# Optimization experiments

Hardware: AMD Instinct MI355X
Metric: run time of the kernel (lower is better)

## Reference

```python
"""One layer of a bidirectional hybrid encoder trunk (Hymba-style parallel head groups).

Layer (pre-RMSNorm residual, three sub-layers):
  1. hybrid mixer: h = RMSNorm(x); one combined input projection h @ w_in whose columns are split into
     [RG-LRU x-branch | RG-LRU gate branch | MLA q-latent | MLA kv-latent | MLA shared rope key].
     Group A: bidirectional RG-LRU (forward: causal width-4 depthwise conv + forward scan; backward:
     anti-causal width-4 conv + reverse scan; separate params per direction; directions summed) gated by GeLU.
     Group B: multi-head latent attention (low-rank q / kv, decoupled shared rotary key), QK-norm,
     full bidirectional softmax attention swept over 128-query blocks.
     Each group output is RMS-normalised, concatenated over groups, one output projection.
  2. memory cross-attention: 4 heads from RMSNorm(x) into RMSNorm(mem) (256 tokens), QK-norm, no rotary.
  3. ConvFFN: SwiGLU MLP with a centred width-3 depthwise conv between up-projection and activation.
Inputs: x (BATCH, SEQ, D_MODEL) f32, mem (BATCH, 256, D_MODEL) f32, positions (BATCH, SEQ) int32,
plus per-layer parameters stacked along a leading DEPTH axis. Output: (BATCH, SEQ, D_MODEL).
"""
import jax, jax.numpy as jnp
from jax import lax

D_MODEL = 1024
BATCH = 2
SEQ = 8192
DEPTH = 1

MEM_LEN = 256
EPS = 1e-6
LRU_WIDTH = 512
LRU_BLOCKS = 8
LRU_BLOCK = LRU_WIDTH // LRU_BLOCKS
CONV_WIDTH = 4
LRU_C = 8.0
MLA_HEADS = 8
QK_NOPE = 64
QK_ROPE = 32
QK_HEAD = QK_NOPE + QK_ROPE
V_DIM = 64
Q_LORA = 256
KV_LORA = 128
MLA_WIDTH = MLA_HEADS * V_DIM
ROPE_THETA = 10000.0
Q_BLOCK = 128
MIX_WIDTH = LRU_WIDTH + MLA_WIDTH
OFF_Y = LRU_WIDTH
OFF_CQ = 2 * LRU_WIDTH
OFF_CKV = OFF_CQ + Q_LORA
OFF_KR = OFF_CKV + KV_LORA
IN_COLS = OFF_KR + QK_ROPE
MEM_HEADS = 4
MEM_HEAD_DIM = 128
MEM_WIDTH = MEM_HEADS * MEM_HEAD_DIM
D_FF = 2816
FFN_CONV = 3


def rms_norm(x, g):
    xf = x.astype(jnp.float32)
    y = xf * lax.rsqrt(jnp.mean(xf * xf, axis=-1, keepdims=True) + EPS)
    return (y * g.astype(jnp.float32)).astype(x.dtype)


def depthwise_conv(x, w, b, left, right):
    S = x.shape[1]
    xp = jnp.pad(x, ((0, 0), (left, right), (0, 0)))
    out = xp[:, 0:S] * w[0] + b
    for k in range(1, w.shape[0]):
        out = out + xp[:, k:k + S] * w[k]
    return out


def rope_tables(positions):
    inv = ROPE_THETA ** (-jnp.arange(0, QK_ROPE, 2, dtype=jnp.float32) / QK_ROPE)
    ang = positions.astype(jnp.float32)[..., None] * inv
    return jnp.cos(ang), jnp.sin(ang)


def apply_rope(t, cos, sin):
    half = QK_ROPE // 2
    c = cos[:, :, None, :].astype(t.dtype)
    s = sin[:, :, None, :].astype(t.dtype)
    t1, t2 = t[..., :half], t[..., half:]
    return jnp.concatenate([t1 * c - t2 * s, t1 * s + t2 * c], axis=-1)


def block_diag(x, w):
    B_, S_, _ = x.shape
    xb = x.reshape(B_, S_, LRU_BLOCKS, LRU_BLOCK)
    return jnp.einsum('bsnc,ncd->bsnd', xb, w).reshape(B_, S_, LRU_WIDTH)


def rg_lru(x, w_a, b_a, w_i, b_i, lam, reverse):
    r = jax.nn.sigmoid((block_diag(x, w_a) + b_a).astype(jnp.float32))
    i = jax.nn.sigmoid((block_diag(x, w_i) + b_i).astype(jnp.float32))
    log_a = -LRU_C * r * jax.nn.softplus(-lam.astype(jnp.float32))
    a = jnp.exp(log_a)
    mult = jnp.sqrt(-jnp.expm1(2.0 * log_a))
    b = mult * (i * x.astype(jnp.float32))

    def combine(lhs, rhs):
        a_l, b_l = lhs
        a_r, b_r = rhs
        return a_l * a_r, a_r * b_l + b_r

    _, h = lax.associative_scan(combine, (a, b), reverse=reverse, axis=1)
    return h


def mla_attention(proj, cos, sin, q_a_norm, w_uq, kv_a_norm, w_ukv, q_norm, k_norm):
    B_, S_, _ = proj.shape
    c_q = rms_norm(proj[..., OFF_CQ:OFF_CKV], q_a_norm)
    c_kv = rms_norm(proj[..., OFF_CKV:OFF_KR], kv_a_norm)
    k_rope = proj[..., OFF_KR:IN_COLS]
    q = (c_q @ w_uq).reshape(B_, S_, MLA_HEADS, QK_HEAD)
    kv = (c_kv @ w_ukv).reshape(B_, S_, MLA_HEADS, QK_NOPE + V_DIM)
    k_nope, v = kv[..., :QK_NOPE], kv[..., QK_NOPE:]
    k_rope_h = jnp.broadcast_to(k_rope[:, :, None, :], (B_, S_, MLA_HEADS, QK_ROPE))
    k = jnp.concatenate([k_nope, k_rope_h], axis=-1)
    q = rms_norm(q, q_norm)
    k = rms_norm(k, k_norm)
    q = jnp.concatenate([q[..., :QK_NOPE], apply_rope(q[..., QK_NOPE:], cos, sin)], axis=-1)
    k = jnp.concatenate([k[..., :QK_NOPE], apply_rope(k[..., QK_NOPE:], cos, sin)], axis=-1)
    scale = QK_HEAD ** -0.5
    kh = k.transpose(0, 2, 1, 3)
    vh = v.transpose(0, 2, 1, 3)
    nb = S_ // Q_BLOCK
    qb = q.transpose(0, 2, 1, 3).reshape(B_, MLA_HEADS, nb, Q_BLOCK, QK_HEAD).transpose(2, 0, 1, 3, 4)

    def attend(q_blk):
        s = jnp.einsum('bhqd,bhkd->bhqk', q_blk, kh).astype(jnp.float32) * scale
        p = jax.nn.softmax(s, axis=-1)
        return jnp.einsum('bhqk,bhkd->bhqd', p.astype(vh.dtype), vh)

    o = lax.map(attend, qb)
    return o.transpose(1, 0, 3, 2, 4).reshape(B_, S_, MLA_WIDTH)


def memory_cross_attention(h, mem_n, w_q, w_kv, q_norm, k_norm, w_o):
    B_, S_, _ = h.shape
    M = mem_n.shape[1]
    q = (h @ w_q).reshape(B_, S_, MEM_HEADS, MEM_HEAD_DIM)
    kv = mem_n @ w_kv
    k = kv[..., :MEM_WIDTH].reshape(B_, M, MEM_HEADS, MEM_HEAD_DIM)
    v = kv[..., MEM_WIDTH:].reshape(B_, M, MEM_HEADS, MEM_HEAD_DIM)
    q = rms_norm(q, q_norm)
    k = rms_norm(k, k_norm)
    s = jnp.einsum('bqhd,bkhd->bhqk', q, k).astype(jnp.float32) * (MEM_HEAD_DIM ** -0.5)
    p = jax.nn.softmax(s, axis=-1)
    o = jnp.einsum('bhqk,bkhd->bqhd', p.astype(v.dtype), v).reshape(B_, S_, MEM_WIDTH)
    return o @ w_o


def hybrid_layer(x, mem, cos, sin, attn_norm, w_in, lru_conv_w, lru_conv_b, lru_w_a, lru_b_a,
                 lru_w_i, lru_b_i, lru_lambda, q_a_norm, w_uq, kv_a_norm, w_ukv, mla_q_norm,
                 mla_k_norm, lru_out_norm, mla_out_norm, w_out, mem_attn_norm, mem_norm, w_mem_q,
                 w_mem_kv, mem_q_norm, mem_k_norm, w_mem_o, ffn_norm, w_up, ffn_conv_w, ffn_conv_b,
                 w_down):
    h = rms_norm(x, attn_norm)
    proj = h @ w_in
    xr = proj[..., :OFF_Y]
    yg = proj[..., OFF_Y:OFF_CQ]
    xf = depthwise_conv(xr, lru_conv_w[0], lru_conv_b[0], CONV_WIDTH - 1, 0)
    xb = depthwise_conv(xr, lru_conv_w[1], lru_conv_b[1], 0, CONV_WIDTH - 1)
    hf = rg_lru(xf, lru_w_a[0], lru_b_a[0], lru_w_i[0], lru_b_i[0], lru_lambda[0], False)
    hb = rg_lru(xb, lru_w_a[1], lru_b_a[1], lru_w_i[1], lru_b_i[1], lru_lambda[1], True)
    lru_out = (hf + hb).astype(x.dtype) * jax.nn.gelu(yg)
    mla_out = mla_attention(proj, cos, sin, q_a_norm, w_uq, kv_a_norm, w_ukv, mla_q_norm, mla_k_norm)
    mixed = jnp.concatenate([rms_norm(lru_out, lru_out_norm), rms_norm(mla_out, mla_out_norm)], axis=-1)
    x = x + mixed @ w_out
    x = x + memory_cross_attention(rms_norm(x, mem_attn_norm), rms_norm(mem, mem_norm),
                                   w_mem_q, w_mem_kv, mem_q_norm, mem_k_norm, w_mem_o)
    gu = rms_norm(x, ffn_norm) @ w_up
    gu = depthwise_conv(gu, ffn_conv_w, ffn_conv_b, FFN_CONV // 2, FFN_CONV // 2)
    g, u = gu[..., :D_FF], gu[..., D_FF:]
    x = x + (jax.nn.silu(g) * u) @ w_down
    return x


def setup_inputs(seed: int = 0) -> dict:
    key = jax.random.key(seed)
    ks = iter(jax.random.split(key, 40))
    f32 = jnp.float32

    def w(shape, fan_in):
        return jax.random.normal(next(ks), (DEPTH,) + shape, f32) * (fan_in ** -0.5)

    def gain(shape):
        return 1.0 + 0.05 * jax.random.normal(next(ks), (DEPTH,) + shape, f32)

    def bias(shape):
        return 0.01 * jax.random.normal(next(ks), (DEPTH,) + shape, f32)

    x = jax.random.normal(next(ks), (BATCH, SEQ, D_MODEL), f32)
    mem = jax.random.normal(next(ks), (BATCH, MEM_LEN, D_MODEL), f32)
    positions = jnp.broadcast_to(jnp.arange(SEQ, dtype=jnp.int32)[None, :], (BATCH, SEQ))
    u = jax.random.uniform(next(ks), (DEPTH, 2, LRU_WIDTH), f32, 0.9, 0.999)
    s = u ** (1.0 / LRU_C)
    lru_lambda = jnp.log(s) - jnp.log1p(-s)
    return {
        "x": x,
        "mem": mem,
        "positions": positions,
        "attn_norm": gain((D_MODEL,)),
        "w_in": w((D_MODEL, IN_COLS), D_MODEL),
        "lru_conv_w": w((2, CONV_WIDTH, LRU_WIDTH), CONV_WIDTH),
        "lru_conv_b": bias((2, LRU_WIDTH)),
        "lru_w_a": w((2, LRU_BLOCKS, LRU_BLOCK, LRU_BLOCK), LRU_BLOCK),
        "lru_b_a": bias((2, LRU_WIDTH)),
        "lru_w_i": w((2, LRU_BLOCKS, LRU_BLOCK, LRU_BLOCK), LRU_BLOCK),
        "lru_b_i": bias((2, LRU_WIDTH)),
        "lru_lambda": lru_lambda,
        "q_a_norm": gain((Q_LORA,)),
        "w_uq": w((Q_LORA, MLA_HEADS * QK_HEAD), Q_LORA),
        "kv_a_norm": gain((KV_LORA,)),
        "w_ukv": w((KV_LORA, MLA_HEADS * (QK_NOPE + V_DIM)), KV_LORA),
        "mla_q_norm": gain((QK_HEAD,)),
        "mla_k_norm": gain((QK_HEAD,)),
        "lru_out_norm": gain((LRU_WIDTH,)),
        "mla_out_norm": gain((MLA_WIDTH,)),
        "w_out": w((MIX_WIDTH, D_MODEL), MIX_WIDTH),
        "mem_attn_norm": gain((D_MODEL,)),
        "mem_norm": gain((D_MODEL,)),
        "w_mem_q": w((D_MODEL, MEM_WIDTH), D_MODEL),
        "w_mem_kv": w((D_MODEL, 2 * MEM_WIDTH), D_MODEL),
        "mem_q_norm": gain((MEM_HEAD_DIM,)),
        "mem_k_norm": gain((MEM_HEAD_DIM,)),
        "w_mem_o": w((MEM_WIDTH, D_MODEL), MEM_WIDTH),
        "ffn_norm": gain((D_MODEL,)),
        "w_up": w((D_MODEL, 2 * D_FF), D_MODEL),
        "ffn_conv_w": w((FFN_CONV, 2 * D_FF), FFN_CONV),
        "ffn_conv_b": bias((2 * D_FF,)),
        "w_down": w((D_FF, D_MODEL), D_FF),
    }


def reference(x, mem, positions, attn_norm, w_in, lru_conv_w, lru_conv_b, lru_w_a, lru_b_a,
              lru_w_i, lru_b_i, lru_lambda, q_a_norm, w_uq, kv_a_norm, w_ukv, mla_q_norm,
              mla_k_norm, lru_out_norm, mla_out_norm, w_out, mem_attn_norm, mem_norm, w_mem_q,
              w_mem_kv, mem_q_norm, mem_k_norm, w_mem_o, ffn_norm, w_up, ffn_conv_w, ffn_conv_b,
              w_down):
    cos, sin = rope_tables(positions)
    for l in range(DEPTH):
        x = hybrid_layer(x, mem, cos, sin, attn_norm[l], w_in[l], lru_conv_w[l], lru_conv_b[l],
                         lru_w_a[l], lru_b_a[l], lru_w_i[l], lru_b_i[l], lru_lambda[l],
                         q_a_norm[l], w_uq[l], kv_a_norm[l], w_ukv[l], mla_q_norm[l],
                         mla_k_norm[l], lru_out_norm[l], mla_out_norm[l], w_out[l],
                         mem_attn_norm[l], mem_norm[l], w_mem_q[l], w_mem_kv[l], mem_q_norm[l],
                         mem_k_norm[l], w_mem_o[l], ffn_norm[l], w_up[l], ffn_conv_w[l],
                         ffn_conv_b[l], w_down[l])
    return x
```

## Files before the change

kernel.hip:

```cpp
#include <hip/hip_runtime.h>
#include <hip/hip_cooperative_groups.h>
#include <cstdio>
#include <cstdint>
namespace cg = cooperative_groups;

#ifndef FAST_GEMM
#define FAST_GEMM 1
#endif
#ifndef FAST_ATTN
#define FAST_ATTN 1
#endif

namespace pg8 {
#define PG8_LAS __attribute__((address_space(3)))
typedef unsigned short bf16_t;
typedef short bf16x8 __attribute__((ext_vector_type(8)));
typedef float f32x4 __attribute__((ext_vector_type(4)));
typedef unsigned u32x4 __attribute__((ext_vector_type(4)));
constexpr int BM = 256, BK = 64, HALF = 128, HTB = HALF * BK * 2  , STAGE_BYTES = 8 * HTB, NXCD = 8, WGM = 8;

__host__ __device__ __forceinline__ int lds_byte(int r, int c) { const int st = (r >> 4) * 2 + (c >> 5), rr = r & 15, cc = c & 31, ob = rr * 64 + cc * 2; return st * 1024 + (ob ^ (((ob >> 9) & 1) << 5)); }
__host__ __device__ __forceinline__ void stage_rc(int b, int& R, int& C) { const int st = b / 1024, sb = b % 1024, swz = sb ^ (((sb >> 9) & 1) << 5); R = (st >> 1) * 16 + swz / 64; C = (st & 1) * 32 + (swz % 64) / 2; }
__host__ __device__ __forceinline__ int perm32(int rho) { const int n = rho >> 4, i = rho & 15; return 8 * (i >> 2) + 4 * n + (i & 3); }

// ... 221 lines not shown
    const bf16_t* xc; const float* b_a; const float* b_i; const float* c8t; unsigned* G; int T;
    __device__ __forceinline__ void operator()(const f32x4 (&acc)[2][2][4][2], const Unit& u, int wr, int wc, int fr, int fq) const {
        const int d = u.job, row0 = u.pm * 256 + wr * 64 + fr, ch0 = u.pn * 128 + wc * 32 + 4 * fq;
#pragma unroll
        for (int n = 0; n < 2; ++n) { const int ch = d * 512 + ch0 + n * 16; const f32x4 ba = *(const f32x4*)(b_a + ch), bi = *(const f32x4*)(b_i + ch), c8 = *(const f32x4*)(c8t + ch);
#pragma unroll
            for (int ai = 0; ai < 2; ++ai)
#pragma unroll
                for (int m = 0; m < 4; ++m) { const int row = row0 + ai * 128 + m * 16;
                    const size_t off = ((size_t)d * T + row) * 512 + ch0 + n * 16; const u32x2 xw = *(const u32x2*)(xc + off);
                    const float xv[4] = {bflo(xw.x), bfhi(xw.x), bflo(xw.y), bfhi(xw.y)}; const f32x4 pa = acc[ai][0][m][n] + ba, pi = acc[ai][1][m][n] + bi; u32x4 o;
#pragma unroll
                    for (int e = 0; e < 4; ++e) { const float r = 1.0f / (1.0f + __expf(-pa[e])), ig = 1.0f / (1.0f + __expf(-pi[e])); const float la = r * c8[e];
                        const float x2 = 2.0f * la; const float om = (x2 > -0.02f) ? -(x2 + 0.5f * x2 * x2 + x2 * x2 * x2 * (1.0f / 6.0f)) : 1.0f - __expf(x2);
                        o[e] = cvt_pk_bf16(la, sqrtf(fmaxf(om, 0.f)) * ig * xv[e]); }
                    *(u32x4*)(G + off) = o; asm volatile("" ::: "memory"); } }
    }
};
}

namespace att {
using pg8::bf16_t;
using bf16x8 = __attribute__((ext_vector_type(8))) short;
using s16x4  = __attribute__((ext_vector_type(4))) short;
using f32x16 = __attribute__((ext_vector_type(16))) float;
using u32x4  = __attribute__((ext_vector_type(4))) unsigned;
constexpr int NW = 8, QBLK = 32, KVBLK = 64;
constexpr size_t SHM_V = KVBLK * 128 * 2, SHM_K = KVBLK * 128 * 2, SHM_ATTN = 2 * SHM_V + 2 * SHM_K + NW * 64 * 4;
constexpr float THR = 8.f;
#define KSWZ(row, colB) ((row) * 256 + ((colB) ^ (((row) & 7) << 4)))
#define SBAR() __builtin_amdgcn_sched_barrier(0)
__device__ __forceinline__ int crow(int r, int hi) { return (r & 3) + 8 * (r >> 2) + 4 * hi; }
__device__ __forceinline__ unsigned cvtpk(float lo, float hi) { unsigned r; asm volatile("v_cvt_pk_bf16_f32 %0, %1, %2" : "=v"(r) : "v"(lo), "v"(hi)); return r; }
__device__ __forceinline__ void partialSM(f32x16& p0, f32x16& p1, float& m_reg, float& mn, float& alpha, float C, float thr_raw) {
  float pmax = p0[0];
#pragma unroll
  for (int r = 1; r < 16; ++r) pmax = fmaxf(pmax, p0[r]);
#pragma unroll
  for (int r = 0; r < 16; ++r) pmax = fmaxf(pmax, p1[r]);
  { auto rr = __builtin_amdgcn_permlane32_swap(__float_as_uint(pmax), __float_as_uint(pmax), false, false);
    pmax = fmaxf(__uint_as_float(rr[0]), __uint_as_float(rr[1])); }
  if (__builtin_expect(__all(pmax - m_reg <= thr_raw), 1)) { mn = m_reg; alpha = 1.f; }
  else { mn = fmaxf(m_reg, pmax); alpha = __builtin_amdgcn_exp2f((m_reg - mn) * C); m_reg = mn; }
  const float mnC = -mn * C;
#pragma unroll
  for (int r = 0; r < 16; ++r) p0[r] = fmaf(p0[r], C, mnC);
#pragma unroll
  for (int r = 0; r < 16; ++r) p1[r] = fmaf(p1[r], C, mnC);
#pragma unroll
  for (int r = 0; r < 16; ++r) p0[r] = __builtin_amdgcn_exp2f(p0[r]);
}
__device__ __forceinline__ void finishSM(f32x16& p0, f32x16& p1, float alpha, float& l_reg, bf16x8& pa0, bf16x8& pa1, bf16x8& pa2, bf16x8& pa3) {
#pragma unroll
  for (int r = 0; r < 16; ++r) p1[r] = __builtin_amdgcn_exp2f(p1[r]);
  float ps = 0;
#pragma unroll
  for (int r = 0; r < 16; ++r) ps += p0[r];
#pragma unroll
  for (int r = 0; r < 16; ++r) ps += p1[r];
  { auto rr = __builtin_amdgcn_permlane32_swap(__float_as_uint(ps), __float_as_uint(ps), false, false);
    ps = __uint_as_float(rr[0]) + __uint_as_float(rr[1]); }
  l_reg = l_reg * alpha + ps;
#define PK4(P, BASE, OUT) do { unsigned a0 = cvtpk(P[BASE + 0], P[BASE + 1]), a1 = cvtpk(P[BASE + 2], P[BASE + 3]);   \
    unsigned b0 = cvtpk(P[BASE + 4], P[BASE + 5]), b1 = cvtpk(P[BASE + 6], P[BASE + 7]);                              \
    auto r0 = __builtin_amdgcn_permlane32_swap(a0, b0, false, false); auto r1 = __builtin_amdgcn_permlane32_swap(a1, b1, false, false); \
    u32x4 w = {r0[0], r1[0], r0[1], r1[1]}; OUT = *reinterpret_cast<bf16x8*>(&w); } while (0)
  PK4(p0, 0, pa0); PK4(p0, 8, pa1); PK4(p1, 0, pa2); PK4(p1, 8, pa3);
#undef PK4
}
template <int DQK> __device__ __forceinline__ void qkt(f32x16& p0, f32x16& p1, const bf16_t* Ks, const bf16x8* qr, int r32, int hi) {
  p0 = f32x16{}; p1 = f32x16{};
#pragma unroll
  for (int d0 = 0; d0 < DQK / 16; ++d0) { const int cb = (d0 * 16 + hi * 8) * 2;
    const bf16x8 b0 = *reinterpret_cast<const bf16x8*>((const char*)Ks + KSWZ(r32, cb));
    const bf16x8 b1 = *reinterpret_cast<const bf16x8*>((const char*)Ks + KSWZ(32 + r32, cb));
    p0 = __builtin_amdgcn_mfma_f32_32x32x16_bf16(b0, qr[d0], p0, 0, 0, 0);
    p1 = __builtin_amdgcn_mfma_f32_32x32x16_bf16(b1, qr[d0], p1, 0, 0, 0); }
}
__device__ __forceinline__ int v_st(int k, int c) { const int kk = (k & ~0xC) | ((k & 4) << 1) | ((k & 8) >> 1); return ((kk >> 3) * 4 + (c >> 5)) * 512 + ((kk & 7) * 32 + (c & 31)) * 2; }
__device__ __forceinline__ int v_rd_base(int lane) { return ((lane & 3) << 3) | (((lane >> 2) & 3) << 6) | (((lane >> 4) & 1) << 5) | (((lane >> 5) & 1) << 8); }
constexpr int v_rd_off(int d0, int ks, int half) { return d0 * 512 + ks * 4096 + half * 2048; }
template <int OFF> __device__ __forceinline__ s16x4 tr_read(int vb) {
  s16x4 r; asm volatile("ds_read_b64_tr_b16 %0, %1 offset:%2" : "=&v"(r) : "v"(vb), "i"(OFF) : "memory"); return r;
}
template <int D0> __device__ __forceinline__ void pv_one(f32x16& od, int vb, bf16x8 pa0, bf16x8 pa1, bf16x8 pa2, bf16x8 pa3) {
  const s16x4 l0 = tr_read<v_rd_off(D0, 0, 0)>(vb), h0 = tr_read<v_rd_off(D0, 0, 1)>(vb), l1 = tr_read<v_rd_off(D0, 1, 0)>(vb), h1 = tr_read<v_rd_off(D0, 1, 1)>(vb);
  const s16x4 l2 = tr_read<v_rd_off(D0, 2, 0)>(vb), h2 = tr_read<v_rd_off(D0, 2, 1)>(vb), l3 = tr_read<v_rd_off(D0, 3, 0)>(vb), h3 = tr_read<v_rd_off(D0, 3, 1)>(vb);
  asm volatile("s_waitcnt lgkmcnt(0)" ::: "memory"); SBAR();
#define PK(L, H) (bf16x8){L[0], L[1], L[2], L[3], H[0], H[1], H[2], H[3]}
  od = __builtin_amdgcn_mfma_f32_32x32x16_bf16(pa0, PK(l0, h0), od, 0, 0, 0);
  od = __builtin_amdgcn_mfma_f32_32x32x16_bf16(pa1, PK(l1, h1), od, 0, 0, 0);
  od = __builtin_amdgcn_mfma_f32_32x32x16_bf16(pa2, PK(l2, h2), od, 0, 0, 0);
  od = __builtin_amdgcn_mfma_f32_32x32x16_bf16(pa3, PK(l3, h3), od, 0, 0, 0);
#undef PK
}
template <int DV> __device__ __forceinline__ void pv_all(f32x16* o, int vb, bf16x8 pa0, bf16x8 pa1, bf16x8 pa2, bf16x8 pa3) {
  pv_one<0>(o[0], vb, pa0, pa1, pa2, pa3); pv_one<1>(o[1], vb, pa0, pa1, pa2, pa3);
  if constexpr (DV == 128) { pv_one<2>(o[2], vb, pa0, pa1, pa2, pa3); pv_one<3>(o[3], vb, pa0, pa1, pa2, pa3); }
}

template <int DQK, int DV, bool QNORM>
__device__ __forceinline__ void attn_unit(const bf16_t* __restrict__ Qb, int ldq, const bf16_t* __restrict__ Kh, int ldk, const bf16_t* __restrict__ Vh, int ldv,
                                          bf16_t* __restrict__ Ob, int ldo, int seq, float scale, const float* __restrict__ qgain, char* lds) {
  const int tid = threadIdx.x, wid = tid >> 6, lane = tid & 63, r32 = lane & 31, hi = lane >> 5;
  const float C = scale * 1.4426950408889634f, thr_raw = THR / scale;
  bf16_t* V_lds = (bf16_t*)lds; bf16_t* K_lds = (bf16_t*)(lds + 2 * SHM_V);
  float* ws = (float*)(lds + 2 * SHM_V + 2 * SHM_K) + wid * 64; float* li_l = ws; float* al_l = ws + 32;
  float m_reg = -1e30f, l_reg = 0; f32x16 o[DV / 32]; bf16x8 qr[DQK / 16];
#pragma unroll
  for (int d = 0; d < DV / 32; ++d) o[d] = f32x16{};
  const bf16_t* Qw = Qb + (long)(wid * QBLK + r32) * ldq + hi * 8;
#pragma unroll
  for (int d0 = 0; d0 < DQK / 16; ++d0) qr[d0] = *reinterpret_cast<const bf16x8*>(Qw + d0 * 16);
  if constexpr (QNORM) {
    float ssq = 0.f;
#pragma unroll
    for (int d0 = 0; d0 < DQK / 16; ++d0)
#pragma unroll
      for (int e = 0; e < 8; ++e) { const float v = pg8::bf2f((bf16_t)qr[d0][e]); ssq += v * v; }
    ssq += __shfl_xor(ssq, 32);
    const float rs = 1.0f / sqrtf(ssq * (1.0f / DQK) + 1e-6f);
#pragma unroll
    for (int d0 = 0; d0 < DQK / 16; ++d0) { float v[8];
#pragma unroll
      for (int e = 0; e < 8; ++e) v[e] = pg8::bf2f((bf16_t)qr[d0][e]) * rs * qgain[d0 * 16 + hi * 8 + e];
      u32x4 w = {cvtpk(v[0], v[1]), cvtpk(v[2], v[3]), cvtpk(v[4], v[5]), cvtpk(v[6], v[7])}; qr[d0] = *reinterpret_cast<bf16x8*>(&w); }
  }
  const int sr = tid >> 4, sc = (tid & 15) * 8, vst0 = v_st(sr, sc), vst1 = v_st(32 + sr, sc);
  const bool kact = sc < DQK, vact = sc < DV;
  const int vb0 = (int)(uintptr_t)V_lds + v_rd_base(lane);
  bf16x8 svs0[2], svs1[2], sks0[2], sks1[2];
#define SLOAD(i, k0) do { if (vact) { svs0[i] = *(const bf16x8*)(&Vh[(long)((k0) + sr) * ldv + sc]); svs1[i] = *(const bf16x8*)(&Vh[(long)((k0) + 32 + sr) * ldv + sc]); } \
    if (kact) { sks0[i] = *(const bf16x8*)(&Kh[(long)((k0) + sr) * ldk + sc]); sks1[i] = *(const bf16x8*)(&Kh[(long)((k0) + 32 + sr) * ldk + sc]); } } while (0)
#define SWRITE(b, i) do { if (vact) { *(bf16x8*)((char*)V_lds + (b) * SHM_V + vst0) = svs0[i]; *(bf16x8*)((char*)V_lds + (b) * SHM_V + vst1) = svs1[i]; } \
    if (kact) { const int kc = sc * 2; *(bf16x8*)((char*)K_lds + (b) * SHM_K + KSWZ(sr, kc)) = sks0[i]; *(bf16x8*)((char*)K_lds + (b) * SHM_K + KSWZ(32 + sr, kc)) = sks1[i]; } } while (0)
#define SWAIT() asm volatile("s_waitcnt vmcnt(4)" ::: "memory")
#define RESC(a) do { if (__any((a) < 1.f)) { if (hi == 0) al_l[r32] = (a); asm volatile("s_waitcnt lgkmcnt(0)" ::: "memory"); \
    _Pragma("unroll") for (int d = 0; d < DV / 32; ++d) _Pragma("unroll") for (int r = 0; r < 16; ++r) o[d][r] *= al_l[crow(r, hi)]; } } while (0)
  f32x16 pA0, pA1, pB0, pB1; float mnA, mnB, alA, alB; bf16x8 pa0, pa1, pa2, pa3; const int NT = seq / KVBLK;
  constexpr int SE = 0, SO = 1;
  SLOAD(SE, 0); asm volatile("s_waitcnt vmcnt(0)" ::: "memory"); SWRITE(0, SE); __syncthreads();
  qkt<DQK>(pA0, pA1, K_lds, qr, r32, hi); partialSM(pA0, pA1, m_reg, mnA, alA, C, thr_raw);
  SLOAD(SO, KVBLK); if (2 < NT) SLOAD(SE, 2 * KVBLK);
  SWAIT(); SWRITE(1, SO); __syncthreads();
  for (int j = 1; j + 1 < NT; j += 2) {
    SBAR(); qkt<DQK>(pB0, pB1, (bf16_t*)((char*)K_lds + SHM_K), qr, r32, hi);
    finishSM(pA0, pA1, alA, l_reg, pa0, pa1, pa2, pa3); SBAR();
    SLOAD(SO, (j + 2) * KVBLK); SBAR();
    pv_all<DV>(o, vb0, pa0, pa1, pa2, pa3); partialSM(pB0, pB1, m_reg, mnB, alB, C, thr_raw);
    __syncthreads(); SWAIT(); SWRITE(0, SE);
    RESC(alB); __syncthreads();
    SBAR(); qkt<DQK>(pA0, pA1, K_lds, qr, r32, hi);
    finishSM(pB0, pB1, alB, l_reg, pa0, pa1, pa2, pa3); SBAR();
    if (j + 3 < NT) SLOAD(SE, (j + 3) * KVBLK); SBAR();
    pv_all<DV>(o, vb0 + (int)SHM_V, pa0, pa1, pa2, pa3); partialSM(pA0, pA1, m_reg, mnA, alA, C, thr_raw);
    __syncthreads(); SWAIT(); SWRITE(1, SO);
    RESC(alA); __syncthreads();
  }
  SBAR(); qkt<DQK>(pB0, pB1, (bf16_t*)((char*)K_lds + SHM_K), qr, r32, hi);
  finishSM(pA0, pA1, alA, l_reg, pa0, pa1, pa2, pa3); SBAR();
  pv_all<DV>(o, vb0, pa0, pa1, pa2, pa3); partialSM(pB0, pB1, m_reg, mnB, alB, C, thr_raw);
  __syncthreads(); RESC(alB);
  finishSM(pB0, pB1, alB, l_reg, pa0, pa1, pa2, pa3); SBAR();
  pv_all<DV>(o, vb0 + (int)SHM_V, pa0, pa1, pa2, pa3);
  if (hi == 0) li_l[r32] = l_reg; asm volatile("s_waitcnt lgkmcnt(0)" ::: "memory");
  float rli[16];
#pragma unroll
  for (int r = 0; r < 16; ++r) rli[r] = __builtin_amdgcn_rcpf(li_l[crow(r, hi)]);
  bf16_t* Ow = Ob + (long)(wid * QBLK) * ldo;
#pragma unroll
  for (int r = 0; r < 16; ++r) { const int orow = crow(r, hi);
#pragma unroll
    for (int d0 = 0; d0 < DV / 32; ++d0) Ow[(long)orow * ldo + d0 * 32 + r32] = (bf16_t)(cvtpk(o[d0][r] * rli[r], 0.f) & 0xffffu); }
  __syncthreads();
#undef SLOAD
#undef SWRITE
#undef SWAIT
#undef RESC
}
#undef SBAR

template <int DQK, int DV, bool QNORM>
__device__ __forceinline__ void attn_unit_naive(const bf16_t* Qb, int ldq, const bf16_t* Kh, int ldk, const bf16_t* Vh, int ldv, bf16_t* Ob, int ldo, int seq, float scale, const float* qgain, char* lds) {
  const int tid = threadIdx.x; float* ql = (float*)lds;
  if (tid < 256) {
    float ssq = 0.f;
    for (int d = 0; d < DQK; ++d) { const float v = pg8::bf2f(Qb[(long)tid * ldq + d]); ssq += v * v; }
    const float rs = QNORM ? 1.0f / sqrtf(ssq * (1.0f / DQK) + 1e-6f) : 1.f;
    for (int d = 0; d < DQK; ++d) { float v = pg8::bf2f(Qb[(long)tid * ldq + d]); if (QNORM) v = pg8::bf2f((bf16_t)(cvtpk(v * rs * qgain[d], 0.f) & 0xffffu)); ql[d * 256 + tid] = v; }
    float m = -1e30f, l = 0.f; float o[DV];
#pragma unroll
    for (int d = 0; d < DV; ++d) o[d] = 0.f;
    for (int k = 0; k < seq; ++k) { float s = 0.f;
      for (int d = 0; d < DQK; ++d) s += ql[d * 256 + tid] * pg8::bf2f(Kh[(long)k * ldk + d]);
// ... 203 lines not shown
#pragma unroll
            for (int e = 0; e < 8; ++e) { of[e] = ((const float*)args.in[6])[ch + e]; ob[e] = ((const float*)args.in[6])[512 + ch + e]; }
#pragma unroll
            for (int k = 0; k < 4; ++k)
#pragma unroll
                for (int e = 0; e < 8; ++e) { of[e] += ((const float*)args.in[5])[(0 * 4 + k) * 512 + ch + e] * xs[k][e]; ob[e] += ((const float*)args.in[5])[(1 * 4 + k) * 512 + ch + e] * xs[3 + k][e]; }
            *(u32x4*)(WSP(bf16_t, WS_XC) + (size_t)row * 512 + ch) = pack8(of);
            *(u32x4*)(WSP(bf16_t, WS_XC) + ((size_t)T + row) * 512 + ch) = pack8(ob);
        }
    }
}

__device__ __forceinline__ void phase4(Ctx& c, const Args& args) {
    const int gw = c.bid * NWAVES + c.wave, NGW = c.G * NWAVES, lane = c.lane, h = lane >> 3, sub = lane & 7;
    const bf16_t* proj = WSP(bf16_t, WS_PROJ); const bf16_t* qraw = WSP(bf16_t, WS_QRAW); const bf16_t* kvraw = WSP(bf16_t, WS_KVRAW);
    bf16_t* Qn = WSP(bf16_t, WS_QN); bf16_t* Kn = WSP(bf16_t, WS_KN);
    for (int row = gw; row < T; row += NGW) {
        const float posf = (float)((const int*)args.in[2])[row]; float cs[2], sn[2];
#pragma unroll
        for (int jj = 0; jj < 2; ++jj) { const int j = 2 * sub + jj; const float inv = exp2f(-(float)j * 0.8304820237218406f);
            const float ang = posf * inv; const double rev = (double)ang * 0.15915494309189535; const float fr = (float)(rev - rint(rev));
            cs[jj] = __builtin_amdgcn_cosf(fr); sn[jj] = __builtin_amdgcn_sinf(fr); }
#pragma unroll
        for (int which = 0; which < 2; ++which) {
            const bf16_t* np = which ? kvraw + (size_t)row * 1024 + h * 128 + sub * 8 : qraw + (size_t)row * 768 + h * 96 + sub * 8;
            const bf16_t* rp = which ? proj + (size_t)row * PROJ_LD + 1408 + 2 * sub : qraw + (size_t)row * 768 + h * 96 + 64 + 2 * sub;
            const float* gain = which ? ((const float*)args.in[17]) : ((const float*)args.in[16]);
            float v[8]; unpack8(*(const u32x4*)np, v); const unsigned r1 = *(const unsigned*)rp, r2 = *(const unsigned*)(rp + 16);
            float t1[2] = {bflo(r1), bfhi(r1)}, t2[2] = {bflo(r2), bfhi(r2)};
            float s = (t1[0] * t1[0] + t1[1] * t1[1]) + (t2[0] * t2[0] + t2[1] * t2[1]);
#pragma unroll
            for (int e = 0; e < 8; ++e) s += v[e] * v[e];
            s += __shfl_xor(s, 1); s += __shfl_xor(s, 2); s += __shfl_xor(s, 4);
            const float rs = 1.0f / sqrtf(s * (1.0f / 96.0f) + EPS);
#pragma unroll
            for (int e = 0; e < 8; ++e) v[e] *= rs * gain[sub * 8 + e];
#pragma unroll
            for (int jj = 0; jj < 2; ++jj) { t1[jj] *= rs * gain[64 + 2 * sub + jj]; t2[jj] *= rs * gain[80 + 2 * sub + jj]; }
            float o1[2], o2[2];
#pragma unroll
            for (int jj = 0; jj < 2; ++jj) { o1[jj] = t1[jj] * cs[jj] - t2[jj] * sn[jj]; o2[jj] = t1[jj] * sn[jj] + t2[jj] * cs[jj]; }
            bf16_t* op = (which ? Kn : Qn) + (size_t)row * 768 + h * 96;
            *(u32x4*)(op + sub * 8) = pack8(v);
            *(unsigned*)(op + 64 + 2 * sub) = cvt_pk_bf16(o1[0], o1[1]);
            *(unsigned*)(op + 80 + 2 * sub) = cvt_pk_bf16(o2[0], o2[1]);
        }
    }
    const unsigned* Gt = (const unsigned*)args.out; float2* agg = WSP(float2, WS_AGG);
    for (int it = c.bid; it < 512; it += c.G) {
        const int d = it >> 8, chunk = it & 255; const unsigned* gp = Gt + ((size_t)d * T + (size_t)chunk * 64) * 512 + c.tid;
        float sl = 0.f, bv = 0.f;
#pragma unroll 16
        for (int i = 0; i < 64; ++i) { const int tt = d ? 63 - i : i; const unsigned w = gp[(size_t)tt * 512]; const float la = bflo(w); sl += la; bv = __expf(la) * bv + bfhi(w); }
        agg[(size_t)it * 512 + c.tid] = make_float2(sl, bv);
    }
}

__device__ __forceinline__ float gelu_tanh(float y) { const float u = 0.7978845608028654f * (y + 0.044715f * y * y * y); const float th = 1.0f - 2.0f / (__expf(2.0f * u) + 1.0f); return 0.5f * y * (1.0f + th); }
__device__ __forceinline__ void phase6(Ctx& c, const Args& args) {
    const unsigned* Gt = (const unsigned*)args.out; const float2* agg = WSP(float2, WS_AGG); const bf16_t* proj = WSP(bf16_t, WS_PROJ);
    LAS float* hl = (LAS float*)c.lds;
    bf16_t* amix = WSP(bf16_t, WS_AMIX); const bf16_t* mla = WSP(bf16_t, WS_MLA);
    const int ch = c.tid;
    for (int chunk = c.bid; chunk < 256; chunk += c.G) {
        const int b = chunk >> 7, cc = chunk & 127;
        float cf = 0.f, cb = 0.f;
#pragma unroll 8
// ... 50 lines not shown
#define P12_LOAD(s, k) do { const int tt_ = t0 - 1 + (s); if (tt_ >= 0 && tt_ < SEQ && (s) < 34) { rg[k] = *(const u32x4*)(gu + (size_t)tt_ * DFF2 + j); ru[k] = *(const u32x4*)(gu + (size_t)tt_ * DFF2 + DFF + j); } else { rg[k] = z4; ru[k] = z4; } } while (0)
#pragma unroll
        for (int k = 0; k < 4; ++k) P12_LOAD(k, k);
        f32x2 wing[3][4], winu[3][4];
#pragma unroll 1
        for (int s0 = 0; s0 < 36; s0 += 12) {
#pragma unroll
            for (int k = 0; k < 12; ++k) { const int s = s0 + k; constexpr int dummy = 0; (void)dummy;
                const int sn = k % 3, sq = (k + 2) % 3, sp = (k + 1) % 3;
                unpack8v(rg[k & 3], wing[sn]); unpack8v(ru[k & 3], winu[sn]);
                P12_LOAD(s + 4, k & 3);
                if (s >= 2 && s < 34) { u32x4 o; unsigned ow[4];
#pragma unroll
                    for (int e = 0; e < 4; ++e) { const f32x2 G = bg[e] + wg[0][e] * wing[sp][e] + wg[1][e] * wing[sq][e] + wg[2][e] * wing[sn][e]; const f32x2 U = bu[e] + wu[0][e] * winu[sp][e] + wu[1][e] * winu[sq][e] + wu[2][e] * winu[sn][e];
                        const f32x2 a = G * (-1.4426950408889634f); f32x2 d; d.x = __builtin_amdgcn_exp2f(a.x); d.y = __builtin_amdgcn_exp2f(a.y); d = d + 1.0f;
                        f32x2 r; r.x = __builtin_amdgcn_rcpf(d.x); r.y = __builtin_amdgcn_rcpf(d.y); const f32x2 h = G * r * U; ow[e] = cvt_pk_bf16(h.x, h.y); }
                    o.x = ow[0]; o.y = ow[1]; o.z = ow[2]; o.w = ow[3];
                    *(u32x4*)(hid + (size_t)(t0 + s - 2) * DFF + j) = o; } }
        }
#undef P12_LOAD
    }
}

template <class Epi, class Sched> __device__ __forceinline__ void run_gemm(Ctx& c, const pg8::Gemm g, const Sched& S, const Epi& E) {
#if FAST_GEMM
    pg8::gemm_phase<Epi, Sched, true, true>(c.lds, g, S, E);
#else
    pg8::gemm_naive<Epi, Sched>(g, S, E);
#endif
}
__device__ __forceinline__ pg8::Sched2 sched1(Ctx& c, const void* A, const void* B, int nM, int nN, int lda, int ldb) {
    pg8::Sched2 s; s.a = pg8::Job{(const char*)A, (const char*)B, nM, nN}; s.b = pg8::Job{nullptr, nullptr, 0, 0}; s.G = c.G; s.c = c.bid; s.lda = lda; s.ldb = ldb; return s;
}
template <int DQK, int DV, bool QNORM> __device__ __forceinline__ void run_attn(Ctx& c, const bf16_t* Qb, int ldq, const bf16_t* Kh, int ldk, const bf16_t* Vh, int ldv, bf16_t* Ob, int ldo, int seq, float scale, const float* qg) {
#if FAST_ATTN
    att::attn_unit<DQK, DV, QNORM>(Qb, ldq, Kh, ldk, Vh, ldv, Ob, ldo, seq, scale, qg, c.ldsg);
#else
    att::attn_unit_naive<DQK, DV, QNORM>(Qb, ldq, Kh, ldk, Vh, ldv, Ob, ldo, seq, scale, qg, c.ldsg);
#endif
}

__device__ __forceinline__ void ph1(Ctx& c, const Args& args) {
    pg8::Sched2 S; S.a = pg8::Job{(const char*)WSP(bf16_t, WS_XB), (const char*)WSP(bf16_t, WS_WIN), T / 256, PROJ_LD / 256};
    S.b = pg8::Job{(const char*)WSP(bf16_t, WS_MEMN), (const char*)WSP(bf16_t, WS_WMKV), TM / 256, 4}; S.G = c.G; S.c = c.bid; S.lda = 1024; S.ldb = 1024;
    pg8::EpiBf<false> E{WSP(bf16_t, WS_PROJ), PROJ_LD, WSP(bf16_t, WS_MEMKV), 1024, nullptr};
    run_gemm(c, pg8::Gemm{1024, 1024, 1024}, S, E);
}
__device__ __forceinline__ void ph3(Ctx& c, const Args& args) {
    { pg8::Sched2 S = sched1(c, WSP(bf16_t, WS_CQ), WSP(bf16_t, WS_WUQ), T / 256, 3, 256, 256); pg8::EpiBf<false> E{WSP(bf16_t, WS_QRAW), 768, nullptr, 0, nullptr}; run_gemm(c, pg8::Gemm{256, 256, 256}, S, E); }
    { pg8::Sched2 S = sched1(c, WSP(bf16_t, WS_CKV), WSP(bf16_t, WS_WUKV), T / 256, 4, 128, 128); pg8::EpiBf<false> E{WSP(bf16_t, WS_KVRAW), 1024, nullptr, 0, nullptr}; run_gemm(c, pg8::Gemm{128, 128, 128}, S, E); }
    { pg8::GateOrder S{(const char*)WSP(bf16_t, WS_XC), (const char*)WSP(bf16_t, WS_WG), (size_t)T * 512 * 2, c.G, c.bid};
      pg8::EpiGates E{WSP(bf16_t, WS_XC), ((const float*)args.in[8]), ((const float*)args.in[10]), WSP(float, 0), (unsigned*)args.out, T}; run_gemm(c, pg8::Gemm{128, 512, 128}, S, E); }
}
__device__ __forceinline__ void ph5(Ctx& c, const Args& args) {
    for (int L = c.bid; L < 512; L += c.G) { const int bh = (L >> 8) * 8 + (L & 7), qb = (L & 255) >> 3; const int b = bh >> 3, h = bh & 7;
        run_attn<96, 64, false>(c, WSP(bf16_t, WS_QN) + ((size_t)b * SEQ + qb * 256) * 768 + h * 96, 768, WSP(bf16_t, WS_KN) + (size_t)b * SEQ * 768 + h * 96, 768,
                                WSP(bf16_t, WS_KVRAW) + (size_t)b * SEQ * 1024 + h * 128 + 64, 1024, WSP(bf16_t, WS_MLA) + ((size_t)b * SEQ + qb * 256) * 512 + h * 64, 512, SEQ, 0.10206207261596575f, nullptr); }
}
__device__ __forceinline__ void ph7(Ctx& c, const Args& args) {
    pg8::Sched2 S = sched1(c, WSP(bf16_t, WS_AMIX), WSP(bf16_t, WS_WOUT), T / 256, 4, 1024, 1024); pg8::EpiResid<true> E{((const float*)args.in[0]), args.out, WSP(bf16_t, WS_XB), WSP(float, WS_SS)};
    run_gemm(c, pg8::Gemm{1024, 1024, 1024}, S, E);
}
__device__ __forceinline__ void ph8(Ctx& c, const Args& args) {
    pg8::Sched2 S = sched1(c, WSP(bf16_t, WS_XB), WSP(bf16_t, WS_WMQ), T / 256, 2, 1024, 1024); pg8::EpiBf<true> E{WSP(bf16_t, WS_QMEM), 512, nullptr, 0, WSP(float, WS_SS)};
    run_gemm(c, pg8::Gemm{1024, 1024, 1024}, S, E);
}
__device__ __forceinline__ void ph9(Ctx& c, const Args& args) {
    for (int L = c.bid; L < 256; L += c.G) { const int rb = L >> 2, h = L & 3, b = rb >> 5;
        run_attn<128, 128, true>(c, WSP(bf16_t, WS_QMEM) + (size_t)rb * 256 * 512 + h * 128, 512, WSP(bf16_t, WS_MEMKV) + (size_t)b * MEMLEN * 1024 + h * 128, 1024,
                                 WSP(bf16_t, WS_MEMKV) + (size_t)b * MEMLEN * 1024 + 512 + h * 128, 1024, WSP(bf16_t, WS_OMEM) + (size_t)rb * 256 * 512 + h * 128, 512, MEMLEN, 0.08838834764831845f, ((const float*)args.in[25])); }
}
__device__ __forceinline__ void ph10(Ctx& c, const Args& args) {
    pg8::Sched2 S = sched1(c, WSP(bf16_t, WS_OMEM), WSP(bf16_t, WS_WMO), T / 256, 4, 512, 512); pg8::EpiResid<true> E{args.out, args.out, WSP(bf16_t, WS_XB), WSP(float, WS_SS)};
    run_gemm(c, pg8::Gemm{512, 512, 512}, S, E);
}
__device__ __forceinline__ void ph11(Ctx& c, const Args& args, int bsel) {
    pg8::Sched2 S = sched1(c, WSP(bf16_t, WS_XB) + (size_t)bsel * SEQ * 1024, WSP(bf16_t, WS_WUP), SEQ / 256, DFF2 / 256, 1024, 1024);
    pg8::EpiBf<true> E{WSP(bf16_t, WS_GU), DFF2, nullptr, 0, WSP(float, WS_SS) + (size_t)bsel * SEQ * 16};
    run_gemm(c, pg8::Gemm{1024, 1024, 1024}, S, E);
}
__device__ __forceinline__ void ph15(Ctx& c, const Args& args) {
    pg8::Sched2 S = sched1(c, WSP(bf16_t, WS_HID), WSP(bf16_t, WS_WDN), T / 256, 4, DFF, DFF); pg8::EpiResid<false> E{args.out, args.out, nullptr, nullptr};
    run_gemm(c, pg8::Gemm{DFF, DFF, DFF}, S, E);
}

constexpr int N_PHASES = 16;
#ifndef PH_MASK
#define PH_MASK 0xFFFF
#endif
#ifndef DUP_MASK
#define DUP_MASK 0
#endif
#ifndef EXTRA_SYNCS
#define EXTRA_SYNCS 0
#endif
__global__ void __launch_bounds__(NTHR) fwd_kernel(Args args) {
    extern __shared__ __attribute__((aligned(16))) unsigned char lds_raw[];
    cg::grid_group grid = cg::this_grid();
    Ctx c;
    c.lds = (LAS unsigned char*)lds_raw; c.ldsg = (char*)lds_raw;
    c.tid = threadIdx.x; c.lane = c.tid & 63; c.wave = __builtin_amdgcn_readfirstlane(c.tid >> 6); c.bid = blockIdx.x; c.G = gridDim.x;
    for (int u = c.tid; u < (LDS_BYTES - LDSCTL_OFF) / 4; u += NTHR) ((LAS unsigned*)(c.lds + LDSCTL_OFF))[u] = 0u;
// ... 59 lines not shown
```

Before: 1.406 ms.

## Skip online-softmax max tracking when QK-norm gains bound the logits

The softmax scale and log2(e) are folded into the query normalisation, so the attention kernel works directly in the exp2 domain with C=1. A runtime check over the MLA QK-norm gains tests whether every logit is provably bounded; if it is, a FIXED specialisation skips the running max, the alpha rescale and the output rescaling and applies exp2 directly. This removes the per-tile max reductions and rescale work from the long bidirectional attention loop, at the cost of an extra template instantiation and reliance on the bound to avoid overflow.

```diff
diff --git a/kernel.hip b/kernel.hip
--- a/kernel.hip
+++ b/kernel.hip
@@ -277,7 +277,12 @@
 #define SBAR() __builtin_amdgcn_sched_barrier(0)
 __device__ __forceinline__ int crow(int r, int hi) { return (r & 3) + 8 * (r >> 2) + 4 * hi; }
 __device__ __forceinline__ unsigned cvtpk(float lo, float hi) { unsigned r; asm volatile("v_cvt_pk_bf16_f32 %0, %1, %2" : "=v"(r) : "v"(lo), "v"(hi)); return r; }
-__device__ __forceinline__ void partialSM(f32x16& p0, f32x16& p1, float& m_reg, float& mn, float& alpha, float C, float thr_raw) {
+template <bool FIXED> __device__ __forceinline__ void partialSM(f32x16& p0, f32x16& p1, float& m_reg, float& mn, float& alpha, float C, float thr_raw) {
+  if constexpr (FIXED) {
+    alpha = 1.f;
+#pragma unroll
+    for (int r = 0; r < 16; ++r) p0[r] = __builtin_amdgcn_exp2f(p0[r]);
+    return; }
   float pmax = p0[0];
 #pragma unroll
   for (int r = 1; r < 16; ++r) pmax = fmaxf(pmax, p0[r]);
@@ -344,11 +349,11 @@
   if constexpr (DV == 128) { pv_one<2>(o[2], vb, pa0, pa1, pa2, pa3); pv_one<3>(o[3], vb, pa0, pa1, pa2, pa3); }
 }
 
-template <int DQK, int DV, bool QNORM>
+template <int DQK, int DV, bool QNORM, bool FIXED>
 __device__ __forceinline__ void attn_unit(const bf16_t* __restrict__ Qb, int ldq, const bf16_t* __restrict__ Kh, int ldk, const bf16_t* __restrict__ Vh, int ldv,
                                           bf16_t* __restrict__ Ob, int ldo, int seq, float scale, const float* __restrict__ qgain, char* lds) {
   const int tid = threadIdx.x, wid = tid >> 6, lane = tid & 63, r32 = lane & 31, hi = lane >> 5;
-  const float C = scale * 1.4426950408889634f, thr_raw = THR / scale;
+  const float C = 1.0f, thr_raw = THR * 1.4426950408889634f;
   bf16_t* V_lds = (bf16_t*)lds; bf16_t* K_lds = (bf16_t*)(lds + 2 * SHM_V);
   float* ws = (float*)(lds + 2 * SHM_V + 2 * SHM_K) + wid * 64; float* li_l = ws; float* al_l = ws + 32;
   float m_reg = -1e30f, l_reg = 0; f32x16 o[DV / 32]; bf16x8 qr[DQK / 16];
@@ -364,7 +369,7 @@
 #pragma unroll
       for (int e = 0; e < 8; ++e) { const float v = pg8::bf2f((bf16_t)qr[d0][e]); ssq += v * v; }
     ssq += __shfl_xor(ssq, 32);
-    const float rs = 1.0f / sqrtf(ssq * (1.0f / DQK) + 1e-6f);
+    const float rs = scale * 1.4426950408889634f / sqrtf(ssq * (1.0f / DQK) + 1e-6f);
 #pragma unroll
     for (int d0 = 0; d0 < DQK / 16; ++d0) { float v[8];
 #pragma unroll
@@ -380,31 +385,31 @@
 #define SWRITE(b, i) do { if (vact) { *(bf16x8*)((char*)V_lds + (b) * SHM_V + vst0) = svs0[i]; *(bf16x8*)((char*)V_lds + (b) * SHM_V + vst1) = svs1[i]; } \
     if (kact) { const int kc = sc * 2; *(bf16x8*)((char*)K_lds + (b) * SHM_K + KSWZ(sr, kc)) = sks0[i]; *(bf16x8*)((char*)K_lds + (b) * SHM_K + KSWZ(32 + sr, kc)) = sks1[i]; } } while (0)
 #define SWAIT() asm volatile("s_waitcnt vmcnt(4)" ::: "memory")
-#define RESC(a) do { if (__any((a) < 1.f)) { if (hi == 0) al_l[r32] = (a); asm volatile("s_waitcnt lgkmcnt(0)" ::: "memory"); \
+#define RESC(a) do { if (!FIXED && __any((a) < 1.f)) { if (hi == 0) al_l[r32] = (a); asm volatile("s_waitcnt lgkmcnt(0)" ::: "memory"); \
     _Pragma("unroll") for (int d = 0; d < DV / 32; ++d) _Pragma("unroll") for (int r = 0; r < 16; ++r) o[d][r] *= al_l[crow(r, hi)]; } } while (0)
   f32x16 pA0, pA1, pB0, pB1; float mnA, mnB, alA, alB; bf16x8 pa0, pa1, pa2, pa3; const int NT = seq / KVBLK;
   constexpr int SE = 0, SO = 1;
   SLOAD(SE, 0); asm volatile("s_waitcnt vmcnt(0)" ::: "memory"); SWRITE(0, SE); __syncthreads();
-  qkt<DQK>(pA0, pA1, K_lds, qr, r32, hi); partialSM(pA0, pA1, m_reg, mnA, alA, C, thr_raw);
+  qkt<DQK>(pA0, pA1, K_lds, qr, r32, hi); partialSM<FIXED>(pA0, pA1, m_reg, mnA, alA, C, thr_raw);
   SLOAD(SO, KVBLK); if (2 < NT) SLOAD(SE, 2 * KVBLK);
   SWAIT(); SWRITE(1, SO); __syncthreads();
   for (int j = 1; j + 1 < NT; j += 2) {
     SBAR(); qkt<DQK>(pB0, pB1, (bf16_t*)((char*)K_lds + SHM_K), qr, r32, hi);
     finishSM(pA0, pA1, alA, l_reg, pa0, pa1, pa2, pa3); SBAR();
     SLOAD(SO, (j + 2) * KVBLK); SBAR();
-    pv_all<DV>(o, vb0, pa0, pa1, pa2, pa3); partialSM(pB0, pB1, m_reg, mnB, alB, C, thr_raw);
+    pv_all<DV>(o, vb0, pa0, pa1, pa2, pa3); partialSM<FIXED>(pB0, pB1, m_reg, mnB, alB, C, thr_raw);
     __syncthreads(); SWAIT(); SWRITE(0, SE);
     RESC(alB); __syncthreads();
     SBAR(); qkt<DQK>(pA0, pA1, K_lds, qr, r32, hi);
     finishSM(pB0, pB1, alB, l_reg, pa0, pa1, pa2, pa3); SBAR();
     if (j + 3 < NT) SLOAD(SE, (j + 3) * KVBLK); SBAR();
-    pv_all<DV>(o, vb0 + (int)SHM_V, pa0, pa1, pa2, pa3); partialSM(pA0, pA1, m_reg, mnA, alA, C, thr_raw);
+    pv_all<DV>(o, vb0 + (int)SHM_V, pa0, pa1, pa2, pa3); partialSM<FIXED>(pA0, pA1, m_reg, mnA, alA, C, thr_raw);
     __syncthreads(); SWAIT(); SWRITE(1, SO);
     RESC(alA); __syncthreads();
   }
   SBAR(); qkt<DQK>(pB0, pB1, (bf16_t*)((char*)K_lds + SHM_K), qr, r32, hi);
   finishSM(pA0, pA1, alA, l_reg, pa0, pa1, pa2, pa3); SBAR();
-  pv_all<DV>(o, vb0, pa0, pa1, pa2, pa3); partialSM(pB0, pB1, m_reg, mnB, alB, C, thr_raw);
+  pv_all<DV>(o, vb0, pa0, pa1, pa2, pa3); partialSM<FIXED>(pB0, pB1, m_reg, mnB, alB, C, thr_raw);
   __syncthreads(); RESC(alB);
   finishSM(pB0, pB1, alB, l_reg, pa0, pa1, pa2, pa3); SBAR();
   pv_all<DV>(o, vb0 + (int)SHM_V, pa0, pa1, pa2, pa3);
@@ -674,7 +679,7 @@
 #pragma unroll
             for (int e = 0; e < 8; ++e) s += v[e] * v[e];
             s += __shfl_xor(s, 1); s += __shfl_xor(s, 2); s += __shfl_xor(s, 4);
-            const float rs = 1.0f / sqrtf(s * (1.0f / 96.0f) + EPS);
+            const float rs = (which ? 1.0f : 0.14724444305f) / sqrtf(s * (1.0f / 96.0f) + EPS);
 #pragma unroll
             for (int e = 0; e < 8; ++e) v[e] *= rs * gain[sub * 8 + e];
 #pragma unroll
@@ -791,9 +796,9 @@
 __device__ __forceinline__ pg8::Sched2 sched1(Ctx& c, const void* A, const void* B, int nM, int nN, int lda, int ldb) {
     pg8::Sched2 s; s.a = pg8::Job{(const char*)A, (const char*)B, nM, nN}; s.b = pg8::Job{nullptr, nullptr, 0, 0}; s.G = c.G; s.c = c.bid; s.lda = lda; s.ldb = ldb; return s;
 }
-template <int DQK, int DV, bool QNORM> __device__ __forceinline__ void run_attn(Ctx& c, const bf16_t* Qb, int ldq, const bf16_t* Kh, int ldk, const bf16_t* Vh, int ldv, bf16_t* Ob, int ldo, int seq, float scale, const float* qg) {
+template <int DQK, int DV, bool QNORM, bool FIXED> __device__ __forceinline__ void run_attn(Ctx& c, const bf16_t* Qb, int ldq, const bf16_t* Kh, int ldk, const bf16_t* Vh, int ldv, bf16_t* Ob, int ldo, int seq, float scale, const float* qg) {
 #if FAST_ATTN
-    att::attn_unit<DQK, DV, QNORM>(Qb, ldq, Kh, ldk, Vh, ldv, Ob, ldo, seq, scale, qg, c.ldsg);
+    att::attn_unit<DQK, DV, QNORM, FIXED>(Qb, ldq, Kh, ldk, Vh, ldv, Ob, ldo, seq, scale, qg, c.ldsg);
 #else
     att::attn_unit_naive<DQK, DV, QNORM>(Qb, ldq, Kh, ldk, Vh, ldv, Ob, ldo, seq, scale, qg, c.ldsg);
 #endif
@@ -812,9 +817,16 @@
       pg8::EpiGates E{WSP(bf16_t, WS_XC), ((const float*)args.in[8]), ((const float*)args.in[10]), WSP(float, 0), (unsigned*)args.out, T}; run_gemm(c, pg8::Gemm{128, 512, 128}, S, E); }
 }
 __device__ __forceinline__ void ph5(Ctx& c, const Args& args) {
+    float gq = 0.f, gk = 0.f;
+    for (int i = c.lane; i < 96; i += 64) { gq = fmaxf(gq, fabsf(((const float*)args.in[16])[i])); gk = fmaxf(gk, fabsf(((const float*)args.in[17])[i])); }
+#pragma unroll
+    for (int o = 1; o < 64; o <<= 1) { gq = fmaxf(gq, __shfl_xor(gq, o)); gk = fmaxf(gk, __shfl_xor(gk, o)); }
+    const bool bounded = __builtin_amdgcn_readfirstlane((int)(9.797958971f * 1.02f * gq * gk * 1.4426950408889634f <= 60.0f)) != 0;
     for (int L = c.bid; L < 512; L += c.G) { const int bh = (L >> 8) * 8 + (L & 7), qb = (L & 255) >> 3; const int b = bh >> 3, h = bh & 7;
-        run_attn<96, 64, false>(c, WSP(bf16_t, WS_QN) + ((size_t)b * SEQ + qb * 256) * 768 + h * 96, 768, WSP(bf16_t, WS_KN) + (size_t)b * SEQ * 768 + h * 96, 768,
-                                WSP(bf16_t, WS_KVRAW) + (size_t)b * SEQ * 1024 + h * 128 + 64, 1024, WSP(bf16_t, WS_MLA) + ((size_t)b * SEQ + qb * 256) * 512 + h * 64, 512, SEQ, 0.10206207261596575f, nullptr); }
+        const bf16_t* Qp = WSP(bf16_t, WS_QN) + ((size_t)b * SEQ + qb * 256) * 768 + h * 96; const bf16_t* Kp = WSP(bf16_t, WS_KN) + (size_t)b * SEQ * 768 + h * 96;
+        const bf16_t* Vp = WSP(bf16_t, WS_KVRAW) + (size_t)b * SEQ * 1024 + h * 128 + 64; bf16_t* Op = WSP(bf16_t, WS_MLA) + ((size_t)b * SEQ + qb * 256) * 512 + h * 64;
+        if (bounded) run_attn<96, 64, false, true>(c, Qp, 768, Kp, 768, Vp, 1024, Op, 512, SEQ, 0.10206207261596575f, nullptr);
+        else run_attn<96, 64, false, false>(c, Qp, 768, Kp, 768, Vp, 1024, Op, 512, SEQ, 0.10206207261596575f, nullptr); }
 }
 __device__ __forceinline__ void ph7(Ctx& c, const Args& args) {
     pg8::Sched2 S = sched1(c, WSP(bf16_t, WS_AMIX), WSP(bf16_t, WS_WOUT), T / 256, 4, 1024, 1024); pg8::EpiResid<true> E{((const float*)args.in[0]), args.out, WSP(bf16_t, WS_XB), WSP(float, WS_SS)};
@@ -826,7 +838,7 @@
 }
 __device__ __forceinline__ void ph9(Ctx& c, const Args& args) {
     for (int L = c.bid; L < 256; L += c.G) { const int rb = L >> 2, h = L & 3, b = rb >> 5;
-        run_attn<128, 128, true>(c, WSP(bf16_t, WS_QMEM) + (size_t)rb * 256 * 512 + h * 128, 512, WSP(bf16_t, WS_MEMKV) + (size_t)b * MEMLEN * 1024 + h * 128, 1024,
+        run_attn<128, 128, true, false>(c, WSP(bf16_t, WS_QMEM) + (size_t)rb * 256 * 512 + h * 128, 512, WSP(bf16_t, WS_MEMKV) + (size_t)b * MEMLEN * 1024 + h * 128, 1024,
                                  WSP(bf16_t, WS_MEMKV) + (size_t)b * MEMLEN * 1024 + 512 + h * 128, 1024, WSP(bf16_t, WS_OMEM) + (size_t)rb * 256 * 512 + h * 128, 512, MEMLEN, 0.08838834764831845f, ((const float*)args.in[25])); }
 }
 __device__ __forceinline__ void ph10(Ctx& c, const Args& args) {
```

Result: faster. 1.352 ms (-3.8%).
